# Kernel tuning notes

Measured on AMD Instinct MI355X. Metric: run time of the kernel, lower is better.

Reference implementation:

```python
import math
import jax, jax.numpy as jnp
from jax import lax

D_MODEL = 2048
BATCH = 4
SEQ = 2048
DEPTH = 2

CTX_LEN = 256
GRID_W = 64
N_EVEN = (DEPTH + 1) // 2
N_ODD = DEPTH // 2
F32 = jnp.float32
EPS = 1e-6

A_HEAD_DIM = 128
A_WIDTH = D_MODEL // 2
A_HEADS = A_WIDTH // A_HEAD_DIM
A_CHUNK = 64
B_WIDTH = D_MODEL - A_WIDTH
CONV_W = 3
AB_SPLITS = [A_WIDTH, 2 * A_WIDTH, 3 * A_WIDTH, 4 * A_WIDTH, 5 * A_WIDTH,
             5 * A_WIDTH + B_WIDTH, 5 * A_WIDTH + 2 * B_WIDTH]
AB_IN_WIDTH = 5 * A_WIDTH + 3 * B_WIDTH
HY_ORDER = 2
HY_EMB = 33
HY_BANDS = (HY_EMB - 1) // 2
HY_FILTER_HIDDEN = 64
HY_DECAY_TARGET = 1e-2
HY_FAST_PCT = 0.3
HY_SLOW_PCT = 1.5
D_FF = 4 * D_MODEL


def rmsnorm(x, g):
    xf = x.astype(F32)
    xf = xf * lax.rsqrt(jnp.mean(xf * xf, axis=-1, keepdims=True) + EPS)
    return xf.astype(x.dtype) * g


def conv3_seq(u, w):
    up = jnp.pad(u, ((0, 0), (1, 1), (0, 0)))
    return w[0] * up[:, :-2] + w[1] * up[:, 1:-1] + w[2] * up[:, 2:]


def conv3_grid(u, w):
    b, l, ch = u.shape
    rows = l // GRID_W
    return conv3_seq(u.reshape(b * rows, GRID_W, ch), w).reshape(b, l, ch)


def heads(t):
    return t.reshape(t.shape[:-1] + (A_HEADS, A_HEAD_DIM))


def rev(t):
    return jnp.flip(t, axis=1)


def hgrn_gates(z, lb):
    f = lb + (1.0 - lb) * jax.nn.sigmoid(z.astype(F32))
    return jnp.log(f), 1.0 - f


def hgrn_state(logf, k, v):
    b = jnp.cumsum(logf, axis=1)
    return jnp.einsum("blhk,blhv->bhkv", k * jnp.exp(b[:, -1:] - b), v)


def hgrn_scan(q, logf, k, v, s0):
    bsz, l, h, dh = q.shape
    n = l // A_CHUNK

    def chunks(t):
        return t.reshape(bsz, n, A_CHUNK, h, dh).transpose(1, 0, 3, 2, 4)

    past_in_chunk = jnp.tril(jnp.ones((A_CHUNK, A_CHUNK), dtype=bool))[:, :, None]

    def step(s, inp):
        qc, gc, kc, vc = inp
        b = jnp.cumsum(gc, axis=2)
        o_inter = jnp.einsum("bhtk,bhkv->bhtv", qc * jnp.exp(b), s)
        diff = jnp.where(past_in_chunk, b[:, :, :, None, :] - b[:, :, None, :, :], -jnp.inf)
        att = jnp.einsum("bhtk,bhsk,bhtsk->bhts", qc, kc, jnp.exp(diff))
        o_intra = jnp.einsum("bhts,bhsv->bhtv", att, vc)
        b_last = b[:, :, -1:, :]
        s_new = jnp.exp(b_last[:, :, 0, :])[..., None] * s + jnp.einsum(
            "bhsk,bhsv->bhkv", kc * jnp.exp(b_last - b), vc)
        return s_new, o_inter + o_intra

    s_fin, o = lax.scan(step, s0, (chunks(q), chunks(logf), chunks(k), chunks(v)))
    return o.transpose(1, 0, 3, 2, 4).reshape(bsz, l, h, dh), s_fin


def hgrn_bidir(q, zf_f, zf_b, v, lb, s0_f, s0_b):
    lg_f, k_f = hgrn_gates(zf_f, lb[0])
    lg_b, k_b = hgrn_gates(zf_b, lb[1])
    q, v = heads(q.astype(F32)), heads(v.astype(F32))
    o_f, s_f = hgrn_scan(q, heads(lg_f), heads(k_f), v, s0_f)
    o_b, s_b = hgrn_scan(rev(q), rev(heads(lg_b)), rev(heads(k_b)), rev(v), s0_b)
    return o_f + rev(o_b), s_f, s_b


def hgrn_context_states(zf_f, zf_b, v, lb):
    lg_f, k_f = hgrn_gates(zf_f, lb[0])
    lg_b, k_b = hgrn_gates(zf_b, lb[1])
    v = heads(v.astype(F32))
    s_f = hgrn_state(heads(lg_f), heads(k_f), v)
    s_b = hgrn_state(rev(heads(lg_b)), rev(heads(k_b)), rev(v))
    return s_f, s_b


def hgrn_readout(o, g, gnorm_g):
    on = rmsnorm(o, gnorm_g.reshape(A_HEADS, A_HEAD_DIM))
    return on.reshape(g.shape).astype(g.dtype) * jax.nn.silu(g)


def hgrn_conv_mixer(h, hc, w_in, conv_w, gnorm_g, w_out, lb, ctx_out):
    zf_f, zf_b, v, q, g, u, gb, gc = jnp.split(h @ w_in, AB_SPLITS, axis=-1)
    if ctx_out:
        czf_f, czf_b, cv, cq, cg, cu, cgb, cgc = jnp.split(hc @ w_in, AB_SPLITS, axis=-1)
        zero = jnp.zeros((hc.shape[0], A_HEADS, A_HEAD_DIM, A_HEAD_DIM), F32)
        oc, s_f, s_b = hgrn_bidir(cq, czf_f, czf_b, cv, lb, zero, zero)
        yc = jnp.concatenate([hgrn_readout(oc, cg, gnorm_g),
                              cgb * conv3_seq(cgc * cu, conv_w)], axis=-1) @ w_out
    else:
        czf_f, czf_b, cv = jnp.split(hc @ w_in[:, :3 * A_WIDTH], 3, axis=-1)
        s_f, s_b = hgrn_context_states(czf_f, czf_b, cv, lb)
        yc = None
    o, _, _ = hgrn_bidir(q, zf_f, zf_b, v, lb, s_f, s_b)
    y = jnp.concatenate([hgrn_readout(o, g, gnorm_g),
                         gb * conv3_grid(gc * u, conv_w)], axis=-1) @ w_out
    return y, yc


def hyena_filters(l, fw1, fb1, fw2, fb2, fw3, fb3, fw4, freq):
    pos = jnp.arange(l, dtype=F32)
    t = jnp.linspace(0.0, 1.0, l, dtype=F32)
    w = 2.0 * math.pi * pos / l
    bands = jnp.linspace(1e-4, HY_BANDS - 1, HY_BANDS, dtype=F32)
    ang = w[:, None] * bands[None, :]
    z = jnp.concatenate([t[:, None], jnp.cos(ang), -jnp.sin(ang)], axis=-1)
    freq = freq.astype(F32)
    hdn = jnp.sin(freq * (z @ fw1.astype(F32) + fb1.astype(F32)))
    hdn = jnp.sin(freq * (hdn @ fw2.astype(F32) + fb2.astype(F32)))
    hdn = jnp.sin(freq * (hdn @ fw3.astype(F32) + fb3.astype(F32)))
    filt = (hdn @ fw4.astype(F32)).reshape(l, HY_ORDER, 2, D_MODEL)
    max_decay = math.log(HY_DECAY_TARGET) / HY_FAST_PCT
    min_decay = math.log(HY_DECAY_TARGET) / HY_SLOW_PCT
    deltas = jnp.abs(jnp.linspace(min_decay, max_decay, D_MODEL, dtype=F32))
    window = jnp.exp(-t[:, None] * deltas[None, :])
    return filt * window[:, None, None, :]


def long_conv(z, filt, skip):
    l = z.shape[1]
    fw, bw = filt[:, 0], filt[:, 1]
    taps = jnp.concatenate([(fw[0] + bw[0])[None], fw[1:], jnp.zeros_like(fw[:1]), bw[:0:-1]], axis=0)
    taps = taps / jnp.sum(jnp.abs(taps), axis=0, keepdims=True)
    zf = z.astype(F32)
    y = jnp.fft.irfft(jnp.fft.rfft(zf, n=2 * l, axis=1) * jnp.fft.rfft(taps, n=2 * l, axis=0)[None],
                      n=2 * l, axis=1)[:, :l]
    return (y + zf * skip.astype(F32)).astype(z.dtype)


def hyena_mixer(h, in_w, short_w, out_w, fparams, skip, conv_fn):
    p = conv_fn(h @ in_w, short_w)
    x1, x2, z = jnp.split(p, 3, axis=-1)
    filt = hyena_filters(h.shape[1], *fparams)
    for o, gate in enumerate((x1, x2)):
        z = gate * long_conv(z, filt[:, o], skip[o])
    return z @ out_w


def sq_relu_mlp(h, w1, w2):
    return jnp.square(jax.nn.relu(h @ w1)) @ w2


def setup_inputs(seed: int = 0) -> dict:
    key = jax.random.key(seed)
    ks = jax.random.split(key, 32)
    D = D_MODEL

    def nrm(k, shape, scale):
        return scale * jax.random.normal(k, shape, F32)

    return {
        "x": nrm(ks[0], (BATCH, SEQ, D), 1.0),
        "c": nrm(ks[1], (BATCH, D), 1.0),
        "ctx": nrm(ks[2], (BATCH, CTX_LEN, D), 1.0),
        "c_ctx": nrm(ks[3], (D,), 1.0),
        "ada_w": nrm(ks[4], (DEPTH, D, 6 * D), D ** -0.5),
        "ada_b": nrm(ks[5], (DEPTH, 6 * D), 0.02),
        "norm_g": 1.0 + nrm(ks[6], (DEPTH, 2, D), 0.02),
        "lb_logits": nrm(ks[7], (2, DEPTH + 1, A_WIDTH), 0.5),
        "ab_w_in": nrm(ks[8], (N_EVEN, D, AB_IN_WIDTH), D ** -0.5),
        "ab_conv_w": nrm(ks[9], (N_EVEN, CONV_W, B_WIDTH), CONV_W ** -0.5),
        "ab_gnorm_g": 1.0 + nrm(ks[10], (N_EVEN, A_WIDTH), 0.02),
        "ab_w_out": nrm(ks[11], (N_EVEN, D, D), D ** -0.5),
        "hy_in_w": nrm(ks[12], (N_ODD, D, 3 * D), D ** -0.5),
        "hy_short_w": nrm(ks[13], (N_ODD, CONV_W, 3 * D), CONV_W ** -0.5),
        "hy_out_w": nrm(ks[14], (N_ODD, D, D), D ** -0.5),
        "hy_fw1": nrm(ks[15], (N_ODD, HY_EMB, HY_FILTER_HIDDEN), HY_EMB ** -0.5),
        "hy_fb1": nrm(ks[16], (N_ODD, HY_FILTER_HIDDEN), 0.02),
        "hy_fw2": nrm(ks[17], (N_ODD, HY_FILTER_HIDDEN, HY_FILTER_HIDDEN), HY_FILTER_HIDDEN ** -0.5),
        "hy_fb2": nrm(ks[18], (N_ODD, HY_FILTER_HIDDEN), 0.02),
        "hy_fw3": nrm(ks[19], (N_ODD, HY_FILTER_HIDDEN, HY_FILTER_HIDDEN), HY_FILTER_HIDDEN ** -0.5),
        "hy_fb3": nrm(ks[20], (N_ODD, HY_FILTER_HIDDEN), 0.02),
        "hy_fw4": nrm(ks[21], (N_ODD, HY_FILTER_HIDDEN, HY_ORDER * 2 * D), HY_FILTER_HIDDEN ** -0.5),
        "hy_freq": 1.0 + nrm(ks[22], (N_ODD, HY_FILTER_HIDDEN), 0.02),
        "hy_skip": nrm(ks[23], (N_ODD, HY_ORDER, D), 0.1),
        "mlp_w1": nrm(ks[24], (DEPTH, D, D_FF), D ** -0.5),
        "mlp_w2": nrm(ks[25], (DEPTH, D_FF, D), D_FF ** -0.5),
        "final_g": 1.0 + nrm(ks[26], (D,), 0.02),
    }


def reference(x, c, ctx, c_ctx, ada_w, ada_b, norm_g, lb_logits, ab_w_in, ab_conv_w, ab_gnorm_g,
              ab_w_out, hy_in_w, hy_short_w, hy_out_w, hy_fw1, hy_fb1, hy_fw2, hy_fb2, hy_fw3,
              hy_fb3, hy_fw4, hy_freq, hy_skip, mlp_w1, mlp_w2, final_g):
    lb_table = jnp.cumsum(jax.nn.softmax(lb_logits.astype(F32), axis=1), axis=1)
    silu_c = jax.nn.silu(c)
    silu_cc = jax.nn.silu(c_ctx)
    xc = ctx
    for l in range(DEPTH):
        even = l % 2 == 0
        ctx_out = any(j % 2 == 0 for j in range(l + 1, DEPTH))
        i = l // 2
        sh1, sc1, g1, sh2, sc2, g2 = [m[:, None, :] for m in
                                       jnp.split(silu_c @ ada_w[l] + ada_b[l], 6, axis=-1)]
        h = rmsnorm(x, norm_g[l, 0]) * (1.0 + sc1) + sh1
        hc, cmod = None, None
        if even or ctx_out:
            n_mod = 6 if ctx_out else 2
            cmod = jnp.split(silu_cc @ ada_w[l][:, :n_mod * D_MODEL] + ada_b[l][:n_mod * D_MODEL], n_mod)
            hc = rmsnorm(xc, norm_g[l, 0]) * (1.0 + cmod[1]) + cmod[0]
        if even:
            y, yc = hgrn_conv_mixer(h, hc, ab_w_in[i], ab_conv_w[i], ab_gnorm_g[i], ab_w_out[i],
                                    lb_table[:, l], ctx_out)
        else:
            fparams = (hy_fw1[i], hy_fb1[i], hy_fw2[i], hy_fb2[i], hy_fw3[i], hy_fb3[i], hy_fw4[i], hy_freq[i])
            y = hyena_mixer(h, hy_in_w[i], hy_short_w[i], hy_out_w[i], fparams, hy_skip[i], conv3_grid)
            yc = hyena_mixer(hc, hy_in_w[i], hy_short_w[i], hy_out_w[i], fparams, hy_skip[i],
                             conv3_seq) if ctx_out else None
        x = x + g1 * y
        x = x + g2 * sq_relu_mlp(rmsnorm(x, norm_g[l, 1]) * (1.0 + sc2) + sh2, mlp_w1[l], mlp_w2[l])
        if ctx_out:
            xc = xc + cmod[2] * yc
            xc = xc + cmod[5] * sq_relu_mlp(rmsnorm(xc, norm_g[l, 1]) * (1.0 + cmod[4]) + cmod[3],
                                            mlp_w1[l], mlp_w2[l])
    return rmsnorm(x, final_g)
```

## Files before the change

### kernel.hip

```cpp
#include <hip/hip_runtime.h>
#include <hip/hip_cooperative_groups.h>
#include <cstdio>
#include <cstdint>
namespace cg = cooperative_groups;
namespace pg8 {
#define PG8_LAS __attribute__((address_space(3)))
typedef unsigned short bf16_t;
typedef short bf16x8 __attribute__((ext_vector_type(8)));
typedef float f32x4 __attribute__((ext_vector_type(4)));
typedef unsigned u32x4 __attribute__((ext_vector_type(4)));
constexpr int BM = 256, BK = 64, HALF = 128, HTB = HALF * BK * 2  , STAGE_BYTES = 8 * HTB, NXCD = 8, WGM = 8;

__host__ __device__ __forceinline__ int lds_byte(int r, int c) { const int st = (r >> 4) * 2 + (c >> 5), rr = r & 15, cc = c & 31, ob = rr * 64 + cc * 2; return st * 1024 + (ob ^ (((ob >> 9) & 1) << 5)); }
__host__ __device__ __forceinline__ void stage_rc(int b, int& R, int& C) { const int st = b / 1024, sb = b % 1024, swz = sb ^ (((sb >> 9) & 1) << 5); R = (st >> 1) * 16 + swz / 64; C = (st & 1) * 32 + (swz % 64) / 2; }
__host__ __device__ __forceinline__ int perm32(int rho) { const int n = rho >> 4, i = rho & 15; return 8 * (i >> 2) + 4 * n + (i & 3); }

struct Unit { int pm, pn; };
struct Gemm { const bf16_t* A; const bf16_t* Bt; int M, N, K; };

struct StaticOrder {
    int nM, nN, nwg, G, c;
    __host__ __device__ void init(int M, int N, int G_, int c_) { nM = M / BM; nN = N / BM; nwg = nM * nN; G = G_; c = c_; }
    __host__ __device__ bool next(int i, Unit& u) const {
        const long L = (long)i * G + c; if (L >= nwg) return false;
// ... 76 lines not shown
            PG8_LDA(At, 1, 1); PG8_STAGE(PG8_SB(1, 0), b3, voffB); PG8_STAGE(PG8_SB(1, 1), b3 + hstep, voffB); PG8_STAGE(PG8_SA(1, 0), a3, voffA);
            PG8_WAIT_V(8); PG8_WAIT_L(0); PG8_BAR; PG8_MMA(1, 0, At, B0); PG8_MMA(1, 1, At, B1); PG8_BAR; PG8_SCHED;
            } else {
            PG8_LDB(B0, 0, 0); PG8_SCHED; PG8_LDA(At, 0, 0); PG8_STAGE(PG8_SA(1, 1), a1 + hstep, voffA);
            PG8_WAIT_L(8); PG8_BAR; PG8_WAIT_L(0); PG8_MMA(0, 0, At, B0); PG8_BAR; PG8_SCHED;
            PG8_LDB(B1, 0, 1); PG8_STAGE(PG8_SB(0, 0), b2, voffB);
            PG8_BAR; PG8_WAIT_L(0); PG8_MMA(0, 1, At, B1); PG8_BAR;
            PG8_LDA(At, 0, 1); PG8_STAGE(PG8_SA(0, 0), a2, voffA);
            PG8_BAR; PG8_WAIT_L(0); PG8_MMA(1, 0, At, B0); PG8_BAR; PG8_SCHED;
            PG8_STAGE(PG8_SB(0, 1), b2 + hstep, voffB);
            PG8_WAIT_V(6); PG8_BAR; PG8_MMA(1, 1, At, B1); PG8_BAR;
            PG8_LDB(B0, 1, 0); PG8_SCHED; PG8_LDA(At, 1, 0); PG8_STAGE(PG8_SA(0, 1), a2 + hstep, voffA);
            PG8_WAIT_L(8); PG8_BAR; PG8_WAIT_L(0); PG8_MMA(0, 0, At, B0); PG8_BAR; PG8_SCHED;
            PG8_LDB(B1, 1, 1); PG8_STAGE(PG8_SB(1, 0), b3, voffB);
            PG8_BAR; PG8_WAIT_L(0); PG8_MMA(0, 1, At, B1); PG8_BAR;
            PG8_LDA(At, 1, 1); PG8_STAGE(PG8_SA(1, 0), a3, voffA);
            PG8_BAR; PG8_WAIT_L(0); PG8_MMA(1, 0, At, B0); PG8_BAR; PG8_SCHED;
            PG8_STAGE(PG8_SB(1, 1), b3 + hstep, voffB);
            PG8_WAIT_V(6); PG8_BAR; PG8_MMA(1, 1, At, B1); PG8_BAR;
            }
        }
        if constexpr (ALIGN_EPI) { if (wr == 0) PG8_BAR; }
        if constexpr (!Epi::AFTER_DRAIN) { E(acc, cur, wr, wc, fr, fq); S.done(cur); }
        if (!has_next) break;
#pragma unroll
        for (int a = 0; a < 2; ++a)
#pragma unroll
            for (int b = 0; b < 2; ++b)
#pragma unroll
                for (int m = 0; m < 4; ++m)
#pragma unroll
                    for (int n = 0; n < 2; ++n) acc[a][b][m][n] = (f32x4){0.f, 0.f, 0.f, 0.f};
        cur = nxt; cA = nA; cB = nB; ++ui;
        if constexpr (ALIGN_EPI) { if (wr == 1) PG8_BAR; }
    }
    PG8_WAIT_V(0);
    if constexpr (!ALIGN_EPI) { if (wr == 0) PG8_BAR; }
    PG8_BAR;
    if constexpr (Epi::AFTER_DRAIN) { E.fused(acc, cur, wr, wc, fr, fq, lds, wid, lane); S.done(cur); }
#undef PG8_SA
#undef PG8_SB
#undef PG8_STAGE
#undef PG8_LDA
#undef PG8_LDB
#undef PG8_MMA
#undef PG8_WAIT_V
#undef PG8_WAIT_L
#undef PG8_BAR
#undef PG8_SCHED
}
}
typedef unsigned short bf16_t;
#define DEV __device__ __forceinline__
constexpr int DM = 2048, NB = 4, SEQ = 2048, MTOK = NB * SEQ, CTXL = 256, MCTX = NB * CTXL, FF = 8192, AW = 1024, NH = 8, DH = 128;
constexpr int NAB = 8192, NHY = 6144;
constexpr float EPS = 1e-6f;
constexpr int LDS_BYTES = 163840;
constexpr size_t SZ_W8K = (size_t)8192 * 2048 * 2, SZ_W2K = (size_t)2048 * 2048 * 2;
constexpr size_t OFF_WIN = 0, OFF_WOUT = OFF_WIN + SZ_W8K, OFF_W1_0 = OFF_WOUT + SZ_W2K, OFF_W2_0 = OFF_W1_0 + SZ_W8K, OFF_HYIN = OFF_W2_0 + SZ_W8K,
                 OFF_HYOUT = OFF_HYIN + (size_t)6144 * 2048 * 2, OFF_W1_1 = OFF_HYOUT + SZ_W2K, OFF_W2_1 = OFF_W1_1 + SZ_W8K, OFF_MOD = OFF_W2_1 + SZ_W8K,
                 OFF_HDN = OFF_MOD + 524288, OFF_H = OFF_HDN + 524288, OFF_BIG = OFF_H + (size_t)9216 * 2048 * 2, OFF_Y = OFF_BIG + (size_t)9216 * 8192 * 2,
                 OFF_X1 = OFF_Y + (size_t)8192 * 2048 * 2, OFF_X2 = OFF_X1 + (size_t)8192 * 2048 * 4, OFF_T1 = OFF_X2 + (size_t)8192 * 2048 * 4,
                 OFF_T2 = OFF_T1 + (size_t)67108864, WS_END = OFF_T2 + (size_t)3 * 33554432;

struct Params {
    const float *x, *c, *ctx, *c_ctx, *ada_w, *ada_b, *norm_g, *lb_logits, *ab_w_in, *ab_conv_w, *ab_gnorm_g, *ab_w_out, *hy_in_w, *hy_short_w, *hy_out_w,
        *fw1, *fb1, *fw2, *fb2, *fw3, *fb3, *fw4, *freq, *skip, *w1, *w2, *final_g;
    float* out; unsigned char* ws; int ph_lo, ph_hi;
};

DEV float bf2f(bf16_t b) { return __uint_as_float(((unsigned)b) << 16); }
DEV unsigned pk2(float lo, float hi) { return pg8::cvt_pk_bf16(lo, hi); }
DEV bf16_t f2bf(float v) { return (bf16_t)(pk2(v, 0.f) & 0xffffu); }
DEV float wave_sum(float v) {
#pragma unroll
    for (int o = 1; o < 64; o <<= 1) v += __shfl_xor(v, o);
    return v;
}
DEV float sigm(float x) { return 1.f / (1.f + __expf(-x)); }
DEV float siluf(float x) { return x / (1.f + __expf(-x)); }
DEV void lds_fence() { asm volatile("s_waitcnt lgkmcnt(0)" ::: "memory"); __builtin_amdgcn_wave_barrier(); }

typedef unsigned u32x4v __attribute__((ext_vector_type(4)));
template <int ACT> struct EpiBf16 {
    static constexpr bool PERM = true, AFTER_DRAIN = false;
    bf16_t* O; int ldc;
    __device__ __forceinline__ void operator()(const pg8::f32x4 (&acc)[2][2][4][2], const pg8::Unit& u, int wr, int wc, int fr, int fq) const {
        const int row0 = u.pm * 256 + wr * 64 + fr, col0 = u.pn * 256 + wc * 32 + 8 * fq;
#pragma unroll
        for (int ai = 0; ai < 2; ++ai)
#pragma unroll
            for (int m = 0; m < 4; ++m) { bf16_t* rowp = O + (size_t)(row0 + ai * 128 + m * 16) * ldc + col0;
#pragma unroll
                for (int bj = 0; bj < 2; ++bj) { pg8::f32x4 v0 = acc[ai][bj][m][0], v1 = acc[ai][bj][m][1];
                    if (ACT == 1) {
#pragma unroll
                        for (int e = 0; e < 4; ++e) { float a = fmaxf(v0[e], 0.f), b = fmaxf(v1[e], 0.f); v0[e] = a * a; v1[e] = b * b; } }
                    u32x4v w; w.x = pk2(v0[0], v0[1]); w.y = pk2(v0[2], v0[3]); w.z = pk2(v1[0], v1[1]); w.w = pk2(v1[2], v1[3]);
                    *(u32x4v*)(rowp + bj * 128) = w; } }
    }
};
struct EpiResid {
    static constexpr bool PERM = false, AFTER_DRAIN = false;
    float* C; const float* R; const float* gate; int gstride;
    __device__ __forceinline__ void operator()(const pg8::f32x4 (&acc)[2][2][4][2], const pg8::Unit& u, int wr, int wc, int fr, int fq) const {
        const int row0 = u.pm * 256 + wr * 64 + fr, col0 = u.pn * 256 + wc * 32 + 4 * fq;
        const float* gp = gate + (size_t)((u.pm * 256) >> 11) * gstride + col0;
        pg8::f32x4 gv[2][2];
#pragma unroll
        for (int bj = 0; bj < 2; ++bj)
#pragma unroll
            for (int n = 0; n < 2; ++n) gv[bj][n] = *(const pg8::f32x4*)(gp + bj * 128 + n * 16);
#pragma unroll
        for (int ai = 0; ai < 2; ++ai)
#pragma unroll
            for (int m = 0; m < 4; ++m) { const size_t ro = (size_t)(row0 + ai * 128 + m * 16) * DM + col0;
#pragma unroll
                for (int bj = 0; bj < 2; ++bj)
#pragma unroll
                    for (int n = 0; n < 2; ++n) { const pg8::f32x4 r = *(const pg8::f32x4*)(R + ro + bj * 128 + n * 16);
                        *(pg8::f32x4*)(C + ro + bj * 128 + n * 16) = r + gv[bj][n] * acc[ai][bj][m][n]; } }
    }
};
struct OrderX {
    int nM, nN, nwg, G, c, ex_n, ex_pm0, ex_nN;
    __device__ void init(int M, int N, int G_, int c_, int exn, int expm0, int exnN) { nM = M / 256; nN = N / 256; nwg = nM * nN; G = G_; c = c_; ex_n = exn; ex_pm0 = expm0; ex_nN = exnN; }
    __device__ bool next(int i, pg8::Unit& u) const {
        const long L = (long)i * G + c; if (L >= nwg + ex_n) return false;
        if (L >= nwg) { const int e = (int)L - nwg; u.pm = ex_pm0 + e / ex_nN; u.pn = e % ex_nN; return true; }
        int wgid = (int)L; { const int q = nwg / 8, r = nwg % 8, xcd = wgid % 8, off = wgid / 8; wgid = (xcd < r ? xcd * (q + 1) : r * (q + 1) + (xcd - r) * q) + off; }
        const int nig = 8 * nN, gid = wgid / nig, fm = gid * 8, gsz = (nM - fm) < 8 ? (nM - fm) : 8;
        u.pm = fm + ((wgid % nig) % gsz); u.pn = (wgid % nig) / gsz; return true;
    }
    __device__ __forceinline__ void a_ready(const pg8::Unit&) const {}
    __device__ __forceinline__ void done(const pg8::Unit&) const {}
};

DEV void transpose_item(const float* __restrict__ W, int K, int N, bf16_t* __restrict__ WT, float* scr, int item, int lane) {
    const int nblk = N / 32, kb = item / nblk, nb = item % nblk, k0 = 64 * kb, n0 = 32 * nb;
#pragma unroll 8
    for (int i = 0; i < 32; ++i) { const int kk = 2 * i + (lane >> 5); scr[kk * 33 + (lane & 31)] = W[(size_t)(k0 + kk) * N + n0 + (lane & 31)]; }
    lds_fence();
    const int c = lane & 7;
#pragma unroll
    for (int j = 0; j < 4; ++j) { const int n = (lane >> 3) + 8 * j; const float* s = scr + (8 * c) * 33 + n;
        u32x4v o; o.x = pk2(s[0], s[33]); o.y = pk2(s[2 * 33], s[3 * 33]); o.z = pk2(s[4 * 33], s[5 * 33]); o.w = pk2(s[6 * 33], s[7 * 33]);
        *(u32x4v*)(WT + (size_t)(n0 + n) * K + k0 + 8 * c) = o; }
    lds_fence();
}
DEV void phase_convert(const Params& p, unsigned char* shm) {
    const int wave = threadIdx.x >> 6, lane = threadIdx.x & 63;
    float* scr = (float*)shm + wave * (64 * 33);
    const int gw = blockIdx.x * 8 + wave, NGW = gridDim.x * 8;
    constexpr int I8 = 32 * 256, I2 = 32 * 64, I6 = 32 * 192, IW2 = 128 * 64;
    constexpr int NIT = I8 + I2 + I8 + IW2 + I6 + I2 + I8 + IW2;
    for (int it = gw; it < NIT; it += NGW) {
        int r = it;
        if (r < I8) { transpose_item(p.ab_w_in, 2048, 8192, (bf16_t*)(p.ws + OFF_WIN), scr, r, lane); continue; } r -= I8;
        if (r < I2) { transpose_item(p.ab_w_out, 2048, 2048, (bf16_t*)(p.ws + OFF_WOUT), scr, r, lane); continue; } r -= I2;
        if (r < I8) { transpose_item(p.w1, 2048, 8192, (bf16_t*)(p.ws + OFF_W1_0), scr, r, lane); continue; } r -= I8;
        if (r < IW2) { transpose_item(p.w2, 8192, 2048, (bf16_t*)(p.ws + OFF_W2_0), scr, r, lane); continue; } r -= IW2;
        if (r < I6) { transpose_item(p.hy_in_w, 2048, 6144, (bf16_t*)(p.ws + OFF_HYIN), scr, r, lane); continue; } r -= I6;
        if (r < I2) { transpose_item(p.hy_out_w, 2048, 2048, (bf16_t*)(p.ws + OFF_HYOUT), scr, r, lane); continue; } r -= I2;
        if (r < I8) { transpose_item(p.w1 + (size_t)2048 * 8192, 2048, 8192, (bf16_t*)(p.ws + OFF_W1_1), scr, r, lane); continue; } r -= I8;
        transpose_item(p.w2 + (size_t)8192 * 2048, 8192, 2048, (bf16_t*)(p.ws + OFF_W2_1), scr, r, lane);
    }
// ... 140 lines not shown
            for (int e = 0; e < 4; ++e) { const unsigned a = uu[e], b = gc[e];
                acc[2 * e] += w[2 * e] * (__uint_as_float(a << 16) * __uint_as_float(b << 16));
                acc[2 * e + 1] += w[2 * e + 1] * (__uint_as_float(a & 0xffff0000u) * __uint_as_float(b & 0xffff0000u)); }
        }
        const u32x4v gb = *(const u32x4v*)(PROJ + (size_t)row * NAB + 6144 + c);
        u32x4v o;
#pragma unroll
        for (int e = 0; e < 4; ++e) o[e] = pk2(acc[2 * e] * __uint_as_float(gb[e] << 16), acc[2 * e + 1] * __uint_as_float(gb[e] & 0xffff0000u));
        *(u32x4v*)(Y + (size_t)row * DM + 1024 + c) = o;
    }
}
DEV void phase_scan_naive(const Params& p, unsigned char* shm) {
    float* Fb = (float*)shm;
    float* Kb = Fb + 4096; float* Qb = Kb + 4096;
    float* Vb = Qb + 4096;
    float* Op = Vb + 1024;
    const bf16_t* PROJ = (const bf16_t*)(p.ws + OFF_BIG);
    const bf16_t* CPROJ = PROJ + (size_t)MTOK * NAB;
    float* OFB = (float*)(p.ws + OFF_T1);
    const int tid = threadIdx.x, lane = tid & 63, wave = tid >> 6;
    const int v = tid & 31, kg = tid >> 5;
    const int tl = tid >> 4, kc = (tid & 15) * 8;
    for (int item = blockIdx.x; item < 256; item += gridDim.x) {
        const int vs = item & 3, dir = (item >> 2) & 1, h = (item >> 3) & 7, b = item >> 6;
        float lbv[8];
#pragma unroll
        for (int e = 0; e < 8; ++e) { const float* lp = p.lb_logits + dir * 3072 + h * 128 + kc + e; const float l0 = lp[0], l1 = lp[1024], l2 = lp[2048];
            const float mx = fmaxf(l0, fmaxf(l1, l2)); const float e0 = expf(l0 - mx), e1 = expf(l1 - mx), e2 = expf(l2 - mx); lbv[e] = e0 / (e0 + e1 + e2); }
        float S[8];
#pragma unroll
        for (int e = 0; e < 8; ++e) S[e] = 0.f;
        float* Oout = OFB + (size_t)dir * MTOK * AW;
        for (int batch = 0; batch < 72; ++batch) {
            const int i0 = batch * 32; const bool isctx = i0 < CTXL;
            {
                const int i = i0 + tl;
                const bf16_t* rp;
                if (isctx) { const int tk = dir ? (CTXL - 1 - i) : i; rp = CPROJ + (size_t)(b * CTXL + tk) * NAB; }
                else { const int jj = i - CTXL; const int tk = dir ? (SEQ - 1 - jj) : jj; rp = PROJ + (size_t)(b * SEQ + tk) * NAB; }
                const u32x4v zz = *(const u32x4v*)(rp + dir * 1024 + h * 128 + kc);
                u32x4v qq = {0u, 0u, 0u, 0u};
                if (!isctx) qq = *(const u32x4v*)(rp + 3072 + h * 128 + kc);
#pragma unroll
                for (int e = 0; e < 4; ++e) {
                    const float z0 = __uint_as_float(zz[e] << 16), z1 = __uint_as_float(zz[e] & 0xffff0000u);
                    const float f0 = lbv[2 * e] + (1.f - lbv[2 * e]) * sigm(z0), f1 = lbv[2 * e + 1] + (1.f - lbv[2 * e + 1]) * sigm(z1);
                    Fb[tl * 128 + kc + 2 * e] = f0; Fb[tl * 128 + kc + 2 * e + 1] = f1;
                    Kb[tl * 128 + kc + 2 * e] = 1.f - f0; Kb[tl * 128 + kc + 2 * e + 1] = 1.f - f1;
                    Qb[tl * 128 + kc + 2 * e] = __uint_as_float(qq[e] << 16); Qb[tl * 128 + kc + 2 * e + 1] = __uint_as_float(qq[e] & 0xffff0000u); }
                if (tid < 128) { const int t2 = tid >> 2, vc = (tid & 3) * 8; const int i2 = i0 + t2;
                    const bf16_t* rp2;
                    if (isctx) { const int tk = dir ? (CTXL - 1 - i2) : i2; rp2 = CPROJ + (size_t)(b * CTXL + tk) * NAB; }
                    else { const int jj = i2 - CTXL; const int tk = dir ? (SEQ - 1 - jj) : jj; rp2 = PROJ + (size_t)(b * SEQ + tk) * NAB; }
                    const u32x4v vv = *(const u32x4v*)(rp2 + 2048 + h * 128 + vs * 32 + vc);
#pragma unroll
                    for (int e = 0; e < 4; ++e) { Vb[t2 * 32 + vc + 2 * e] = __uint_as_float(vv[e] << 16); Vb[t2 * 32 + vc + 2 * e + 1] = __uint_as_float(vv[e] & 0xffff0000u); } }
            }
            __syncthreads();
            for (int t = 0; t < 32; ++t) {
                const pg8::f32x4 f0 = *(const pg8::f32x4*)(Fb + t * 128 + kg * 8), f1 = *(const pg8::f32x4*)(Fb + t * 128 + kg * 8 + 4);
                const pg8::f32x4 k0 = *(const pg8::f32x4*)(Kb + t * 128 + kg * 8), k1 = *(const pg8::f32x4*)(Kb + t * 128 + kg * 8 + 4);
                const pg8::f32x4 q0 = *(const pg8::f32x4*)(Qb + t * 128 + kg * 8), q1 = *(const pg8::f32x4*)(Qb + t * 128 + kg * 8 + 4);
                const float vv = Vb[t * 32 + v];
                float o = 0.f;
#pragma unroll
                for (int e = 0; e < 4; ++e) { S[e] = f0[e] * S[e] + k0[e] * vv; o += S[e] * q0[e]; S[4 + e] = f1[e] * S[4 + e] + k1[e] * vv; o += S[4 + e] * q1[e]; }
                o += __shfl_xor(o, 32);
                if (lane < 32) Op[(t * 8 + wave) * 32 + v] = o;
            }
            __syncthreads();
            if (!isctx) {
#pragma unroll
                for (int r = 0; r < 2; ++r) { const int idx = tid + 512 * r, t = idx >> 5, vv = idx & 31;
                    float s = 0.f;
#pragma unroll
                    for (int w = 0; w < 8; ++w) s += Op[(t * 8 + w) * 32 + vv];
                    const int jj = i0 + t - CTXL; const int tk = dir ? (SEQ - 1 - jj) : jj;
                    Oout[(size_t)(b * SEQ + tk) * AW + h * 128 + vs * 32 + vv] = s; }
            }
        }
        __syncthreads();
    }
}
DEV void phase_readout(const Params& p) {
    const bf16_t* PROJ = (const bf16_t*)(p.ws + OFF_BIG);
    const float* OF = (const float*)(p.ws + OFF_T1); const float* OB = OF + (size_t)MTOK * AW;
    bf16_t* Y = (bf16_t*)(p.ws + OFF_Y);
    const int wave = threadIdx.x >> 6, lane = threadIdx.x & 63;
    const int gw = blockIdx.x * 8 + wave, NGW = gridDim.x * 8;
    for (int row = gw; row < MTOK; row += NGW) {
        const int c0 = lane * 16;
        float o[16]; float ss = 0.f;
#pragma unroll
        for (int j = 0; j < 4; ++j) { const pg8::f32x4 a = *(const pg8::f32x4*)(OF + (size_t)row * AW + c0 + 4 * j), bq = *(const pg8::f32x4*)(OB + (size_t)row * AW + c0 + 4 * j);
#pragma unroll
            for (int e = 0; e < 4; ++e) { o[4 * j + e] = a[e] + bq[e]; ss += o[4 * j + e] * o[4 * j + e]; } }
        ss += __shfl_xor(ss, 1); ss += __shfl_xor(ss, 2); ss += __shfl_xor(ss, 4);
        const float rstd = rsqrtf(ss * (1.f / DH) + EPS);
#pragma unroll
        for (int hh = 0; hh < 2; ++hh) {
            const u32x4v gg = *(const u32x4v*)(PROJ + (size_t)row * NAB + 4096 + c0 + 8 * hh);
            u32x4v w;
#pragma unroll
            for (int e = 0; e < 4; ++e) { const int ci = 8 * hh + 2 * e;
                const float g0 = __uint_as_float(gg[e] << 16), g1 = __uint_as_float(gg[e] & 0xffff0000u);
                w[e] = pk2(o[ci] * rstd * p.ab_gnorm_g[c0 + ci] * siluf(g0), o[ci + 1] * rstd * p.ab_gnorm_g[c0 + ci + 1] * siluf(g1)); }
            *(u32x4v*)(Y + (size_t)row * DM + c0 + 8 * hh) = w; }
    }
}
DEV void phase_hyprep(const Params& p, unsigned char* shm) {
    const bf16_t* P = (const bf16_t*)(p.ws + OFF_BIG);
    bf16_t* T2 = (bf16_t*)(p.ws + OFF_T2);
    const int wave = threadIdx.x >> 6, lane = threadIdx.x & 63;
    float* scr = (float*)shm + wave * (64 * 65);
    const int gw = blockIdx.x * 8 + wave, NGW = gridDim.x * 8;
    for (int it = gw; it < 128 * 96; it += NGW) {
        const int ct = it % 96, tt = it / 96, tok0 = tt * 64, c0 = ct * 64;
#pragma unroll 8
        for (int i = 0; i < 64; ++i) scr[i * 65 + lane] = bf2f(P[(size_t)(tok0 + i) * NHY + c0 + lane]);
        lds_fence();
        const int which = c0 >> 11;
        bf16_t* dst = T2 + (size_t)which * (2048 * 8192) + (size_t)(c0 - which * 2048) * 8192 + tok0 + lane;
        for (int cc = 0; cc < 64; ++cc) {
            const float w0 = p.hy_short_w[c0 + cc], w1 = p.hy_short_w[NHY + c0 + cc], w2 = p.hy_short_w[2 * NHY + c0 + cc];
            const float cen = scr[lane * 65 + cc];
            const float lf = lane > 0 ? scr[(lane - 1) * 65 + cc] : 0.f;
            const float rt = lane < 63 ? scr[(lane + 1) * 65 + cc] : 0.f;
            dst[(size_t)cc * 8192] = f2bf(w0 * lf + w1 * cen + w2 * rt);
        }
        lds_fence();
    }
    __syncthreads();
}
DEV void phase_longconv_naive(const Params& p, unsigned char* shm) {
    float* Tn = (float*)shm; float* Za = Tn + 4096; float* Zb = Za + 8192; float* red = Zb + 8192;
    bf16_t* T2 = (bf16_t*)(p.ws + OFF_T2);
    const float* TAPS = (const float*)(p.ws + OFF_T1);
    const int tid = threadIdx.x, lane = tid & 63, wave = tid >> 6;
    for (int d = blockIdx.x; d < DM; d += gridDim.x) {
        bf16_t* ZT = T2 + (size_t)2 * (2048 * 8192) + (size_t)d * 8192;
        const bf16_t* X1T = T2 + (size_t)d * 8192; const bf16_t* X2T = T2 + (size_t)(2048 * 8192) + (size_t)d * 8192;
        for (int idx = tid; idx < 8192; idx += 512) Za[idx] = bf2f(ZT[idx]);
        for (int o = 0; o < 2; ++o) {
            const float* T = TAPS + ((size_t)(o * 2048 + d)) * 4096;
            float tv[8]; float s = 0.f;
#pragma unroll
            for (int r = 0; r < 8; ++r) { tv[r] = T[tid + 512 * r]; s += fabsf(tv[r]); }
            s = wave_sum(s); if (lane == 0) red[wave] = s;
            __syncthreads();
            float tot = 0.f;
#pragma unroll
            for (int w = 0; w < 8; ++w) tot += red[w];
            const float inv = 1.f / tot;
#pragma unroll
            for (int r = 0; r < 8; ++r) Tn[tid + 512 * r] = tv[r] * inv;
            __syncthreads();
            const float* src = o == 0 ? Za : Zb; float* dst = o == 0 ? Zb : Za;
            float acc[4][4];
#pragma unroll
            for (int b = 0; b < 4; ++b)
#pragma unroll
                for (int j = 0; j < 4; ++j) acc[b][j] = 0.f;
            for (int si = 0; si < 512; ++si) {
                const int m0 = 4 * (tid - si) + 2048;
                const pg8::f32x4 lo = *(const pg8::f32x4*)(Tn + m0 - 4), hi = *(const pg8::f32x4*)(Tn + m0);
                float tw[8]; tw[0] = lo[0]; tw[1] = lo[1]; tw[2] = lo[2]; tw[3] = lo[3]; tw[4] = hi[0]; tw[5] = hi[1]; tw[6] = hi[2]; tw[7] = hi[3];
#pragma unroll
                for (int b = 0; b < 4; ++b) { const pg8::f32x4 zz = *(const pg8::f32x4*)(src + b * 2048 + 4 * si);
#pragma unroll
                    for (int j = 0; j < 4; ++j)
#pragma unroll
                        for (int i = 0; i < 4; ++i) acc[b][j] += tw[4 + j - i] * zz[i]; }
            }
            const float skip = p.skip[o * 2048 + d];
            const bf16_t* gate = o == 0 ? X1T : X2T;
            float res[4][4];
#pragma unroll
            for (int b = 0; b < 4; ++b)
#pragma unroll
                for (int j = 0; j < 4; ++j) { const int t = 4 * tid + j; res[b][j] = bf2f(gate[b * 2048 + t]) * (acc[b][j] + src[b * 2048 + t] * skip); }
#pragma unroll
            for (int b = 0; b < 4; ++b)
#pragma unroll
                for (int j = 0; j < 4; ++j) dst[b * 2048 + 4 * tid + j] = res[b][j];
            __syncthreads();
        }
        for (int idx = tid; idx < 8192; idx += 512) ZT[idx] = f2bf(Za[idx]);
        __syncthreads();
    }
}
typedef float f32x16 __attribute__((ext_vector_type(16)));
DEV void phase_longconv_mfma(const Params& p, unsigned char* shm) {
    unsigned char* TC = shm;
    unsigned char* ZA = shm + 65792;
    unsigned char* ZB = ZA + 25600;
    float* red = (float*)(ZB + 25600);
    bf16_t* T2 = (bf16_t*)(p.ws + OFF_T2);
    const float* TAPS = (const float*)(p.ws + OFF_T1);
    const int tid = threadIdx.x, lane = tid & 63, wave = __builtin_amdgcn_readfirstlane(tid >> 6);
    for (int i = tid; i < 2 * 64 * 5; i += 512) { const int bufi = i / 320, r = i % 320, hc = r / 5, part = r % 5; const int col = hc < 32 ? hc : 256 + hc;
        *(u32x4v*)((bufi ? ZB : ZA) + col * 80 + part * 16) = (u32x4v){0u, 0u, 0u, 0u}; }
    const int nt = wave, n = lane & 31, g = lane >> 5, il = n & 7, ih = n >> 3;
    const int dlo = (8 * nt - 63) > -63 ? (8 * nt - 63) : -63, dhi = (8 * nt + 7) < 63 ? (8 * nt + 7) : 63;
    for (int d = blockIdx.x; d < DM; d += gridDim.x) {
        bf16_t* ZT = T2 + (size_t)2 * (2048 * 8192) + (size_t)d * 8192;
        const bf16_t* X1T = T2 + (size_t)d * 8192; const bf16_t* X2T = T2 + (size_t)(2048 * 8192) + (size_t)d * 8192;
        __syncthreads();
#pragma unroll
        for (int r = 0; r < 2; ++r) { const int e0 = (tid + 512 * r) * 8, b = e0 >> 11, t = e0 & 2047, s1 = t >> 5, s2 = t & 31;
            *(u32x4v*)(ZA + ((4 * s1 + b + 32) * 40 + s2) * 2) = *(const u32x4v*)(ZT + e0); }
        for (int o = 0; o < 2; ++o) {
            {
                const float* T = TAPS + ((size_t)(o * 2048 + d)) * 4096;
                const int mb = 4088 - 8 * tid;
                float v[16];
#pragma unroll
                for (int i = 0; i < 4; ++i) { pg8::f32x4 f = {0.f, 0.f, 0.f, 0.f}; if (mb + 4 * i < 4096) f = *(const pg8::f32x4*)(T + mb + 4 * i);
                    v[4 * i] = f[0]; v[4 * i + 1] = f[1]; v[4 * i + 2] = f[2]; v[4 * i + 3] = f[3]; }
                float s = 0.f;
#pragma unroll
                for (int i = 8; i < 16; ++i) s += fabsf(v[i]);
                if (tid == 511) {
#pragma unroll
                    for (int i = 1; i < 8; ++i) s += fabsf(v[i]); }
                s = wave_sum(s); if (lane == 0) red[o * 8 + wave] = s;
#pragma unroll
                for (int c = 0; c < 8; ++c) { u32x4v w; w.x = pk2(v[8 + c], v[7 + c]); w.y = pk2(v[6 + c], v[5 + c]); w.z = pk2(v[4 + c], v[3 + c]); w.w = pk2(v[2 + c], v[1 + c]);
                    *(u32x4v*)(TC + c * 8224 + tid * 16) = w; }
            }
            __syncthreads();
            float tot = 0.f;
#pragma unroll
            for (int w = 0; w < 8; ++w) tot += red[o * 8 + w];
            const float inv = 1.f / tot;
            unsigned char* src = o == 0 ? ZA : ZB;
            const unsigned char* ap = TC + il * 8224 + 2 * (2048 + 8 * (g - ih)) - 64 * dlo;
            const unsigned char* bp = src + ((32 * nt + n + 32) * 40 + 8 * g) * 2 - 320 * dlo;
            f32x16 acc0, acc1;
#pragma unroll
            for (int i = 0; i < 16; ++i) { acc0[i] = 0.f; acc1[i] = 0.f; }
            pg8::bf16x8 a0 = *(const pg8::bf16x8*)ap, a1 = *(const pg8::bf16x8*)(ap + 32), b0 = *(const pg8::bf16x8*)bp, b1 = *(const pg8::bf16x8*)(bp + 32);
            for (int dl = dlo; dl < dhi; ++dl) {
                ap -= 64; bp -= 320;
                const pg8::bf16x8 na0 = *(const pg8::bf16x8*)ap, na1 = *(const pg8::bf16x8*)(ap + 32), nb0 = *(const pg8::bf16x8*)bp, nb1 = *(const pg8::bf16x8*)(bp + 32);
                acc0 = __builtin_amdgcn_mfma_f32_32x32x16_bf16(a0, b0, acc0, 0, 0, 0);
                acc1 = __builtin_amdgcn_mfma_f32_32x32x16_bf16(a1, b1, acc1, 0, 0, 0);
                a0 = na0; a1 = na1; b0 = nb0; b1 = nb1;
            }
            acc0 = __builtin_amdgcn_mfma_f32_32x32x16_bf16(a0, b0, acc0, 0, 0, 0);
            acc1 = __builtin_amdgcn_mfma_f32_32x32x16_bf16(a1, b1, acc1, 0, 0, 0);
            const float skip = p.skip[o * 2048 + d];
            const bf16_t* gate = o == 0 ? X1T : X2T;
            const int j = n >> 2, b = n & 3, t1 = 8 * nt + j;
#pragma unroll
            for (int rg = 0; rg < 4; ++rg) {
                const int t2 = 8 * rg + 4 * g, gidx = b * 2048 + 32 * t1 + t2, lo = ((4 * t1 + b + 32) * 40 + t2) * 2;
                const unsigned long long gg = *(const unsigned long long*)(gate + gidx), zz = *(const unsigned long long*)(src + lo);
                float val[4];
#pragma unroll
                for (int e = 0; e < 4; ++e) { const float gv = __uint_as_float((unsigned)((gg >> (16 * e)) & 0xffffull) << 16), zv = __uint_as_float((unsigned)((zz >> (16 * e)) & 0xffffull) << 16);
                    val[e] = gv * (inv * (acc0[4 * rg + e] + acc1[4 * rg + e]) + zv * skip); }
                const unsigned long long ov = (unsigned long long)pk2(val[0], val[1]) | ((unsigned long long)pk2(val[2], val[3]) << 32);
                if (o == 0) *(unsigned long long*)(ZB + lo) = ov; else *(unsigned long long*)(ZT + gidx) = ov;
            }
            __syncthreads();
        }
    }
}
DEV void phase_transback(const Params& p, unsigned char* shm) {
    const bf16_t* ZT = (const bf16_t*)(p.ws + OFF_T2) + (size_t)2 * (2048 * 8192);
    bf16_t* Y = (bf16_t*)(p.ws + OFF_Y);
    const int wave = threadIdx.x >> 6, lane = threadIdx.x & 63;
    unsigned short* scr = (unsigned short*)shm + wave * (64 * 66);
    const int gw = blockIdx.x * 8 + wave, NGW = gridDim.x * 8;
    for (int it = gw; it < 32 * 128; it += NGW) {
        const int ct = it & 31, tt = it >> 5, c0 = ct * 64, tok0 = tt * 64;
#pragma unroll 8
        for (int i = 0; i < 64; ++i) scr[i * 66 + lane] = ZT[(size_t)(c0 + i) * 8192 + tok0 + lane];
        lds_fence();
#pragma unroll 8
        for (int t = 0; t < 64; ++t) Y[(size_t)(tok0 + t) * DM + c0 + lane] = scr[lane * 66 + t];
        lds_fence();
    }
    __syncthreads();
}

enum { P_PREP = 0, P_NORM0, P_GEMM_IN, P_SCAN, P_READOUT, P_GEMM_OUT0, P_NORM0B, P_GEMM_UP0, P_GEMM_DN0, P_NORM1, P_GEMM_HYIN, P_HYPREP, P_LCONV, P_TRANSB,
       P_GEMM_OUT1, P_NORM1B, P_GEMM_UP1, P_GEMM_DN1, P_FINAL, NPHASE };

template <int KK, int NN, class Epi>
DEV void run_gemm(unsigned char* shm, const bf16_t* A, const bf16_t* Bt, const Epi& E, int exn, int expm0, int exnN) {
    pg8::Gemm g; g.A = A; g.Bt = Bt; g.M = MTOK; g.N = NN; g.K = KK;
    OrderX S; S.init(MTOK, NN, gridDim.x, blockIdx.x, exn, expm0, exnN);
    pg8::gemm_phase<Epi, OrderX, true, true>((PG8_LAS unsigned char*)shm, g, S, E);
}

__global__ __launch_bounds__(512, 2) void mega(Params p) {
    extern __shared__ __attribute__((aligned(16))) unsigned char shm[];
    cg::grid_group grid = cg::this_grid();
    const int lo = p.ph_lo, hi = p.ph_hi;
#ifndef KEEPMASK
#define KEEPMASK 0xFFFFFFFFu
#endif
#define IN(k) ((((KEEPMASK) >> (k)) & 1u) && lo <= (k) && (k) < hi)
#define SEAM(k) do { if (IN(k) && IN((k) + 1)) grid.sync(); } while (0)
#define WS(T, off) ((T*)(p.ws + (off)))
    if (IN(P_PREP)) {
#ifndef NO_ADA
        phase_ada(p, shm); __syncthreads();
#endif
#ifndef NO_HDN
        phase_hdn(p, shm); __syncthreads();
#endif
#ifndef NO_CONV
        phase_convert(p, shm);
#endif
    }
    SEAM(P_PREP);
    if (IN(P_NORM0)) {
        norm_rows(p.x, MTOK, SEQ, p.norm_g, WS(float, OFF_MOD), 12288, 0, DM, WS(bf16_t, OFF_H));
        norm_rows(p.ctx, MCTX, MCTX, p.norm_g, WS(float, OFF_MOD) + (size_t)4 * 12288, 0, 0, DM, WS(bf16_t, OFF_H) + (size_t)MTOK * DM);
    }
    SEAM(P_NORM0);
    if (IN(P_GEMM_IN)) { EpiBf16<0> E; E.O = WS(bf16_t, OFF_BIG); E.ldc = NAB; run_gemm<2048, NAB>(shm, WS(bf16_t, OFF_H), WS(bf16_t, OFF_WIN), E, 48, 32, 12); }
    SEAM(P_GEMM_IN);
    if (IN(P_SCAN)) { phase_convbranch(p); phase_scan_naive(p, shm); }
    SEAM(P_SCAN);
    if (IN(P_READOUT)) phase_readout(p);
    SEAM(P_READOUT);
    if (IN(P_GEMM_OUT0)) { EpiResid E; E.gstride = 12288; E.R = p.x; E.C = WS(float, OFF_X1); E.gate = WS(float, OFF_MOD) + 2 * DM;
        run_gemm<2048, DM>(shm, WS(bf16_t, OFF_Y), WS(bf16_t, OFF_WOUT), E, 0, 0, 1); }
    SEAM(P_GEMM_OUT0);
    if (IN(P_NORM0B)) norm_rows(WS(float, OFF_X1), MTOK, SEQ, p.norm_g + DM, WS(float, OFF_MOD), 12288, 3 * DM, 4 * DM, WS(bf16_t, OFF_H));
    SEAM(P_NORM0B);
    if (IN(P_GEMM_UP0)) { EpiBf16<1> E; E.O = WS(bf16_t, OFF_BIG); E.ldc = FF; run_gemm<2048, FF>(shm, WS(bf16_t, OFF_H), WS(bf16_t, OFF_W1_0), E, 0, 0, 1); }
    SEAM(P_GEMM_UP0);
    if (IN(P_GEMM_DN0)) { EpiResid E; E.gstride = 12288; E.R = WS(float, OFF_X1); E.C = WS(float, OFF_X2); E.gate = WS(float, OFF_MOD) + 5 * DM;
        run_gemm<8192, DM>(shm, WS(bf16_t, OFF_BIG), WS(bf16_t, OFF_W2_0), E, 0, 0, 1); }
    SEAM(P_GEMM_DN0);
    if (IN(P_NORM1)) { norm_rows(WS(float, OFF_X2), MTOK, SEQ, p.norm_g + 2 * DM, WS(float, OFF_MOD) + (size_t)5 * 12288, 12288, 0, DM, WS(bf16_t, OFF_H)); phase_taps(p); }
    SEAM(P_NORM1);
    if (IN(P_GEMM_HYIN)) { EpiBf16<0> E; E.O = WS(bf16_t, OFF_BIG); E.ldc = NHY; run_gemm<2048, NHY>(shm, WS(bf16_t, OFF_H), WS(bf16_t, OFF_HYIN), E, 0, 0, 1); }
    SEAM(P_GEMM_HYIN);
    if (IN(P_HYPREP)) phase_hyprep(p, shm);
    SEAM(P_HYPREP);
    if (IN(P_LCONV)) phase_longconv_mfma(p, shm);
    SEAM(P_LCONV);
    if (IN(P_TRANSB)) phase_transback(p, shm);
    SEAM(P_TRANSB);
    if (IN(P_GEMM_OUT1)) { EpiResid E; E.gstride = 12288; E.R = WS(float, OFF_X2); E.C = WS(float, OFF_X1); E.gate = WS(float, OFF_MOD) + (size_t)5 * 12288 + 2 * DM;
        run_gemm<2048, DM>(shm, WS(bf16_t, OFF_Y), WS(bf16_t, OFF_HYOUT), E, 0, 0, 1); }
    SEAM(P_GEMM_OUT1);
    if (IN(P_NORM1B)) norm_rows(WS(float, OFF_X1), MTOK, SEQ, p.norm_g + 3 * DM, WS(float, OFF_MOD) + (size_t)5 * 12288, 12288, 3 * DM, 4 * DM, WS(bf16_t, OFF_H));
    SEAM(P_NORM1B);
    if (IN(P_GEMM_UP1)) { EpiBf16<1> E; E.O = WS(bf16_t, OFF_BIG); E.ldc = FF; run_gemm<2048, FF>(shm, WS(bf16_t, OFF_H), WS(bf16_t, OFF_W1_1), E, 0, 0, 1); }
    SEAM(P_GEMM_UP1);
    if (IN(P_GEMM_DN1)) { EpiResid E; E.gstride = 12288; E.R = WS(float, OFF_X1); E.C = WS(float, OFF_X2); E.gate = WS(float, OFF_MOD) + (size_t)5 * 12288 + 5 * DM;
        run_gemm<8192, DM>(shm, WS(bf16_t, OFF_BIG), WS(bf16_t, OFF_W2_1), E, 0, 0, 1); }
    SEAM(P_GEMM_DN1);
    if (IN(P_FINAL)) final_norm_rows(WS(float, OFF_X2), p.final_g, p.out);
#undef IN
#undef SEAM
#undef WS
}

extern "C" void kernel_launch(void* const* d_in, const int* in_sizes, int n_in, void* d_out, int out_size, void* d_ws, size_t ws_size, hipStream_t stream) {
    static int grid = 0;
    if (grid == 0) {
        if (n_in != 27 || ws_size < WS_END) { fprintf(stderr, "kernel_launch: unexpected n_in %d or workspace %zu < %zu\n", n_in, ws_size, (size_t)WS_END); grid = -1; return; }
        int dev = 0, cus = 0, per_cu = 0;
        hipGetDevice(&dev); hipDeviceGetAttribute(&cus, hipDeviceAttributeMultiprocessorCount, dev);
        if (hipFuncSetAttribute((const void*)mega, hipFuncAttributeMaxDynamicSharedMemorySize, LDS_BYTES) != hipSuccess) { fprintf(stderr, "kernel_launch: hipFuncSetAttribute failed\n"); grid = -1; return; }
        if (hipOccupancyMaxActiveBlocksPerMultiprocessor(&per_cu, (const void*)mega, 512, LDS_BYTES) != hipSuccess || per_cu < 1) { fprintf(stderr, "kernel_launch: occupancy query gave %d\n", per_cu); per_cu = 1; }
        (void)hipGetLastError();
        grid = cus * per_cu;
    }
    if (grid < 0) return;
    Params p{};
    const float** f = (const float**)&p;
    for (int i = 0; i < 27; ++i) f[i] = (const float*)d_in[i];
    p.out = (float*)d_out; p.ws = (unsigned char*)d_ws; p.ph_lo = 0; p.ph_hi = NPHASE;
    void* args[] = {&p};
    hipError_t e = hipLaunchCooperativeKernel((const void*)mega, dim3(grid), dim3(512), args, LDS_BYTES, stream);
    if (e != hipSuccess) fprintf(stderr, "cooperative launch failed: %s (grid %d)\n", hipGetErrorString(e), grid);
}
```

Before: 4.014 ms.

## Replace naive HGRN2 scan with chunked MFMA-based gated linear recurrence

```diff
diff --git a/kernel.hip b/kernel.hip
--- a/kernel.hip
+++ b/kernel.hip
@@ -182,6 +182,7 @@
 DEV void lds_fence() { asm volatile("s_waitcnt lgkmcnt(0)" ::: "memory"); __builtin_amdgcn_wave_barrier(); }
 
 typedef unsigned u32x4v __attribute__((ext_vector_type(4)));
+typedef float f32x16 __attribute__((ext_vector_type(16)));
 template <int ACT> struct EpiBf16 {
     static constexpr bool PERM = true, AFTER_DRAIN = false;
     bf16_t* O; int ldc;
@@ -488,6 +489,118 @@
         __syncthreads();
     }
 }
+DEV const bf16_t* scan_row(const bf16_t* PROJ, const bf16_t* CPROJ, int b, int dir, int c, int t) {
+    const int i = 64 * c + t;
+    if (c < 4) { const int tk = dir ? (CTXL - 1 - i) : i; return CPROJ + (size_t)(b * CTXL + tk) * NAB; }
+    const int jj = i - CTXL; const int tk = dir ? (SEQ - 1 - jj) : jj; return PROJ + (size_t)(b * SEQ + tk) * NAB;
+}
+DEV void phase_scan_mfma(const Params& p, unsigned char* shm) {
+    unsigned char* Qt = shm;
+    unsigned char* Kt = Qt + 17408;
+    unsigned char* KtT = Kt + 17408;
+    unsigned char* Vt = KtT + 18432;
+    unsigned char* Att = Vt + 4608;
+    unsigned char* St = Att + 9216;
+    float* psum = (float*)(St + 8704);
+    float* E1 = psum + 512; float* E2 = E1 + 128;
+    const bf16_t* PROJ = (const bf16_t*)(p.ws + OFF_BIG);
+    const bf16_t* CPROJ = PROJ + (size_t)MTOK * NAB;
+    float* OFB = (float*)(p.ws + OFF_T1);
+    const int tid = threadIdx.x, lane = tid & 63, wave = __builtin_amdgcn_readfirstlane(tid >> 6);
+    const int k = tid & 127, tq = tid >> 7, vv = tid & 31, tg = tid >> 5, r = lane & 31, hh = lane >> 5;
+    for (int item = blockIdx.x; item < 256; item += gridDim.x) {
+        const int vs = item & 3, dir = (item >> 2) & 1, h = (item >> 3) & 7, b = item >> 6;
+        float lb;
+        { const float* lp = p.lb_logits + dir * 3072 + h * 128 + k; const float l0 = lp[0], l1 = lp[1024], l2 = lp[2048];
+          const float mx = fmaxf(l0, fmaxf(l1, l2)); const float e0 = expf(l0 - mx), e1 = expf(l1 - mx), e2 = expf(l2 - mx); lb = e0 / (e0 + e1 + e2); }
+        float* Oout = OFB + (size_t)dir * MTOK * AW;
+        f32x16 S;
+#pragma unroll
+        for (int i = 0; i < 16; ++i) S[i] = 0.f;
+        unsigned short zr[16], qr[16], vr[4];
+        const int zcol = dir * 1024 + h * 128 + k, qcol = 3072 + h * 128 + k, vcol = 2048 + h * 128 + vs * 32 + vv;
+#define SCAN_LOAD(cidx) do { const int c_ = (cidx); \
+        _Pragma("unroll") for (int i_ = 0; i_ < 16; ++i_) { const bf16_t* rp_ = scan_row(PROJ, CPROJ, b, dir, c_, 16 * tq + i_); zr[i_] = rp_[zcol]; qr[i_] = c_ < 4 ? (unsigned short)0 : rp_[qcol]; } \
+        _Pragma("unroll") for (int i_ = 0; i_ < 4; ++i_) { const bf16_t* rp_ = scan_row(PROJ, CPROJ, b, dir, c_, 4 * tg + i_); vr[i_] = rp_[vcol]; } } while (0)
+        SCAN_LOAD(0);
+        for (int c = 0; c < 36; ++c) {
+            const bool isctx = c < 4;
+            float bl[16], kk[16], qf[16]; float run = 0.f;
+#pragma unroll
+            for (int i = 0; i < 16; ++i) { const float z = bf2f(zr[i]); const float f = lb + (1.f - lb) * sigm(z); run += __logf(f); bl[i] = run; kk[i] = 1.f - f; qf[i] = bf2f(qr[i]); }
+            const unsigned long long vpack = (unsigned long long)vr[0] | ((unsigned long long)vr[1] << 16) | ((unsigned long long)vr[2] << 32) | ((unsigned long long)vr[3] << 48);
+            psum[tq * 128 + k] = run;
+            if (c + 1 < 36) SCAN_LOAD(c + 1);
+            __syncthreads();
+            const float p0 = psum[k], p1 = psum[128 + k], p2 = psum[256 + k], p3 = psum[384 + k];
+            const float rho = p0 + p1, blast = (p0 + p1) + (p2 + p3);
+            const float off = tq == 0 ? 0.f : (tq == 1 ? p0 : (tq == 2 ? rho : rho + p2));
+            unsigned kt_pk[8];
+#pragma unroll
+            for (int i = 0; i < 16; i += 2) {
+                const float a0 = fminf(fmaxf(off + bl[i] - rho, -80.f), 80.f), a1 = fminf(fmaxf(off + bl[i + 1] - rho, -80.f), 80.f);
+                const float eq0 = __expf(a0), eq1 = __expf(a1), ek0 = __expf(-a0), ek1 = __expf(-a1);
+                const unsigned qq = pk2(qf[i] * eq0, qf[i + 1] * eq1), kq = pk2(kk[i] * ek0, kk[i + 1] * ek1);
+                const int t = 16 * tq + i;
+                *(unsigned short*)(Qt + t * 272 + k * 2) = (unsigned short)(qq & 0xffffu); *(unsigned short*)(Qt + (t + 1) * 272 + k * 2) = (unsigned short)(qq >> 16);
+                *(unsigned short*)(Kt + t * 272 + k * 2) = (unsigned short)(kq & 0xffffu); *(unsigned short*)(Kt + (t + 1) * 272 + k * 2) = (unsigned short)(kq >> 16);
+                kt_pk[i >> 1] = kq;
+            }
+            *(u32x4v*)(KtT + k * 144 + (16 * tq) * 2) = (u32x4v){kt_pk[0], kt_pk[1], kt_pk[2], kt_pk[3]};
+            *(u32x4v*)(KtT + k * 144 + (16 * tq + 8) * 2) = (u32x4v){kt_pk[4], kt_pk[5], kt_pk[6], kt_pk[7]};
+            *(unsigned long long*)(Vt + vv * 144 + (4 * tg) * 2) = vpack;
+            if (tq == 0) { E1[k] = __expf(fmaxf(rho, -80.f)); E2[k] = __expf(fmaxf(blast - rho, -80.f)); }
+            __syncthreads();
+            if (wave < 4) {
+#pragma unroll
+                for (int rg = 0; rg < 4; ++rg) { const int k0 = 32 * wave + 8 * rg + 4 * hh; const pg8::f32x4 e1 = *(const pg8::f32x4*)(E1 + k0);
+#pragma unroll
+                    for (int e = 0; e < 4; ++e) S[4 * rg + e] *= e1[e];
+                    *(unsigned long long*)(St + r * 272 + k0 * 2) = (unsigned long long)pk2(S[4 * rg], S[4 * rg + 1]) | ((unsigned long long)pk2(S[4 * rg + 2], S[4 * rg + 3]) << 32); }
+            } else if (!isctx && wave >= 5) {
+                const int si = wave == 7 ? 1 : 0, ti = wave == 5 ? 0 : 1;
+                f32x16 acc;
+#pragma unroll
+                for (int i = 0; i < 16; ++i) acc[i] = 0.f;
+#pragma unroll
+                for (int ks = 0; ks < 8; ++ks) { const pg8::bf16x8 a = *(const pg8::bf16x8*)(Kt + (32 * si + r) * 272 + (16 * ks + 8 * hh) * 2), bq = *(const pg8::bf16x8*)(Qt + (32 * ti + r) * 272 + (16 * ks + 8 * hh) * 2);
+                    acc = __builtin_amdgcn_mfma_f32_32x32x16_bf16(a, bq, acc, 0, 0, 0); }
+                const int t = 32 * ti + r;
+#pragma unroll
+                for (int rg = 0; rg < 4; ++rg) { const int s0 = 32 * si + 8 * rg + 4 * hh; float m[4];
+#pragma unroll
+                    for (int e = 0; e < 4; ++e) m[e] = (s0 + e <= t) ? acc[4 * rg + e] : 0.f;
+                    *(unsigned long long*)(Att + t * 144 + s0 * 2) = (unsigned long long)pk2(m[0], m[1]) | ((unsigned long long)pk2(m[2], m[3]) << 32); }
+            }
+            __syncthreads();
+            if (wave < 4) {
+#pragma unroll
+                for (int ks = 0; ks < 4; ++ks) { const pg8::bf16x8 a = *(const pg8::bf16x8*)(KtT + (32 * wave + r) * 144 + (16 * ks + 8 * hh) * 2), bv = *(const pg8::bf16x8*)(Vt + r * 144 + (16 * ks + 8 * hh) * 2);
+                    S = __builtin_amdgcn_mfma_f32_32x32x16_bf16(a, bv, S, 0, 0, 0); }
+#pragma unroll
+                for (int rg = 0; rg < 4; ++rg) { const pg8::f32x4 e2 = *(const pg8::f32x4*)(E2 + 32 * wave + 8 * rg + 4 * hh);
+#pragma unroll
+                    for (int e = 0; e < 4; ++e) S[4 * rg + e] *= e2[e]; }
+            } else if (!isctx && wave < 6) {
+                const int ti = wave - 4;
+                f32x16 acc;
+#pragma unroll
+                for (int i = 0; i < 16; ++i) acc[i] = 0.f;
+#pragma unroll
+                for (int ks = 0; ks < 8; ++ks) { const pg8::bf16x8 a = *(const pg8::bf16x8*)(Qt + (32 * ti + r) * 272 + (16 * ks + 8 * hh) * 2), bs = *(const pg8::bf16x8*)(St + r * 272 + (16 * ks + 8 * hh) * 2);
+                    acc = __builtin_amdgcn_mfma_f32_32x32x16_bf16(a, bs, acc, 0, 0, 0); }
+                const int nks = ti == 0 ? 2 : 4;
+                for (int ks = 0; ks < nks; ++ks) { const pg8::bf16x8 a = *(const pg8::bf16x8*)(Att + (32 * ti + r) * 144 + (16 * ks + 8 * hh) * 2), bv = *(const pg8::bf16x8*)(Vt + r * 144 + (16 * ks + 8 * hh) * 2);
+                    acc = __builtin_amdgcn_mfma_f32_32x32x16_bf16(a, bv, acc, 0, 0, 0); }
+#pragma unroll
+                for (int i = 0; i < 16; ++i) { const int t = 32 * ti + (i & 3) + 8 * (i >> 2) + 4 * hh; const int jj = 64 * (c - 4) + t; const int tk = dir ? (SEQ - 1 - jj) : jj;
+                    Oout[(size_t)(b * SEQ + tk) * AW + h * 128 + vs * 32 + r] = acc[i]; }
+            }
+        }
+        __syncthreads();
+#undef SCAN_LOAD
+    }
+}
 DEV void phase_readout(const Params& p) {
     const bf16_t* PROJ = (const bf16_t*)(p.ws + OFF_BIG);
     const float* OF = (const float*)(p.ws + OFF_T1); const float* OB = OF + (size_t)MTOK * AW;
@@ -595,7 +708,6 @@
         __syncthreads();
     }
 }
-typedef float f32x16 __attribute__((ext_vector_type(16)));
 DEV void phase_longconv_mfma(const Params& p, unsigned char* shm) {
     unsigned char* TC = shm;
     unsigned char* ZA = shm + 65792;
@@ -730,7 +842,7 @@
     SEAM(P_NORM0);
     if (IN(P_GEMM_IN)) { EpiBf16<0> E; E.O = WS(bf16_t, OFF_BIG); E.ldc = NAB; run_gemm<2048, NAB>(shm, WS(bf16_t, OFF_H), WS(bf16_t, OFF_WIN), E, 48, 32, 12); }
     SEAM(P_GEMM_IN);
-    if (IN(P_SCAN)) { phase_convbranch(p); phase_scan_naive(p, shm); }
+    if (IN(P_SCAN)) { phase_convbranch(p); phase_scan_mfma(p, shm); }
     SEAM(P_SCAN);
     if (IN(P_READOUT)) phase_readout(p);
     SEAM(P_READOUT);
```

Measured after the change: 3.722 ms. 1.08x faster.
